# Optimization experiments

Measured on AMD Instinct MI355X. Metric: run time of the kernel, lower is better.

## Reference

```python
import jax, jax.numpy as jnp
from jax import lax
import numpy as np

D_MODEL = 1024
BATCH = 32
SEQ = 256
DEPTH = 2
DEC_BATCH = 4
DEC_SEQ = 1024
PAST_LEN = 256

GRID_W = 64
NA_HEADS = 8
NA_HEAD_DIM = 64
NA_WIDTH = NA_HEADS * NA_HEAD_DIM
NA_WIN_ROWS = 8
NA_WIN_COLS = 16
SSD_HEADS = 16
SSD_HEAD_DIM = 64
SSD_D_INNER = SSD_HEADS * SSD_HEAD_DIM
SSD_GROUPS = 2
SSD_STATE = 128
SSD_CONV = 5
SSD_XBC = SSD_D_INNER + 2 * SSD_GROUPS * SSD_STATE
RET_HEADS = 4
RET_QK_DIM = 256
RET_V_DIM = 512
RET_QK_W = RET_HEADS * RET_QK_DIM
RET_V_W = RET_HEADS * RET_V_DIM
SCAN_CHUNK = 64
FFN_HIDDEN = ((8 * D_MODEL + 3 * 256 - 1) // (3 * 256)) * 256
ROPE_BASE = 10000.0
EPS = 1e-6
L0_SPLITS = (NA_WIDTH, 2 * NA_WIDTH, 3 * NA_WIDTH, 3 * NA_WIDTH + SSD_D_INNER,
             3 * NA_WIDTH + SSD_D_INNER + SSD_XBC)
L0_IN = 3 * NA_WIDTH + SSD_D_INNER + SSD_XBC + 2 * SSD_HEADS
L0_MIX = NA_WIDTH + SSD_D_INNER
L1_SPLITS = (RET_QK_W, 2 * RET_QK_W, 2 * RET_QK_W + RET_V_W)
L1_IN = 2 * RET_QK_W + 2 * RET_V_W


F32 = jnp.float32


def rmsnorm(x, w):
    x32 = x.astype(F32)
    y = x32 * lax.rsqrt(jnp.mean(x32 * x32, axis=-1, keepdims=True) + EPS)
    return (y * w.astype(F32)).astype(x.dtype)


def adaln(cond, mod_w, mod_b):
    mod = jax.nn.silu(cond) @ mod_w + mod_b
    if mod.ndim == 2:
        mod = mod[:, None, :]
    return jnp.split(mod, 6, axis=-1)


def swiglu(h, w1, w3, w2):
    return (jax.nn.silu(h @ w1) * (h @ w3)) @ w2


def axial_rope(x):
    l, dh = x.shape[1], x.shape[-1]
    t = jnp.arange(l)
    row = (t // GRID_W).astype(F32)
    col = (t % GRID_W).astype(F32)
    half = dh // 2
    freqs = ROPE_BASE ** (-jnp.arange(0, half, 2, dtype=F32) / half)
    ang = jnp.concatenate([row[:, None] * freqs, col[:, None] * freqs], axis=-1)
    cos, sin = jnp.cos(ang)[:, None, :], jnp.sin(ang)[:, None, :]
    xr = x.astype(F32).reshape(x.shape[:-1] + (dh // 2, 2))
    x1, x2 = xr[..., 0], xr[..., 1]
    out = jnp.stack([x1 * cos - x2 * sin, x1 * sin + x2 * cos], axis=-1)
    return out.reshape(x.shape).astype(x.dtype)


def chunked_scan(q, k, v, log_a, s0):
    b, l, h, dk = q.shape
    dv = v.shape[-1]
    nc = l // SCAN_CHUNK

    def to_chunks(t):
        return jnp.moveaxis(t.astype(F32).reshape((b, nc, SCAN_CHUNK) + t.shape[2:]), 1, 0)

    lower = jnp.tril(jnp.ones((SCAN_CHUNK, SCAN_CHUNK), bool))[None, :, :, None]

    def step(s, inp):
        qi, ki, vi, ai = inp
        cs = jnp.cumsum(ai, axis=1)
        diff = cs[:, :, None, :] - cs[:, None, :, :]
        decay = jnp.exp(jnp.where(lower, diff, -jnp.inf))
        scores = jnp.einsum('bihd,bjhd->bijh', qi, ki) * decay
        y = jnp.einsum('bijh,bjhe->bihe', scores, vi)
        y = y + jnp.einsum('bihd,bhde->bihe', qi * jnp.exp(cs)[..., None], s)
        tail = jnp.exp(cs[:, -1:, :] - cs)
        s_new = (jnp.exp(cs[:, -1, :])[:, :, None, None] * s
                 + jnp.einsum('bjhd,bjhe->bhde', ki * tail[..., None], vi))
        return s_new, y

    s_fin, ys = lax.scan(step, s0.astype(F32), (to_chunks(q), to_chunks(k), to_chunks(v), to_chunks(log_a)))
    return jnp.moveaxis(ys, 0, 1).reshape(b, l, h, dv), s_fin


def bidir_scan(q, k, v_f, v_b, a_f, a_b, s0):
    flip = lambda t: jnp.flip(t, axis=1)
    y_f, s_f = chunked_scan(q, k, v_f, a_f, s0[:, 0])
    y_b, s_b = chunked_scan(flip(q), flip(k), flip(v_b), flip(a_b), s0[:, 1])
    return y_f + flip(y_b), jnp.stack([s_f, s_b], axis=1)


def depthwise_conv(x, w, b):
    pad = SSD_CONV // 2
    out = lax.conv_general_dilated(x, w[:, None, :].astype(x.dtype), window_strides=(1,),
                                   padding=[(pad, pad)], dimension_numbers=('NWC', 'WIO', 'NWC'),
                                   feature_group_count=x.shape[-1])
    return out + b


def ssd_mixer(z, xbc, dt_raw, conv_w, conv_b, a_log, dt_bias, d_skip, norm_w, s0):
    b, l, _ = z.shape
    xbc = jax.nn.silu(depthwise_conv(xbc, conv_w, conv_b)).astype(F32)
    xs, bs, cs = jnp.split(xbc, (SSD_D_INNER, SSD_D_INNER + SSD_GROUPS * SSD_STATE), axis=-1)
    rep = SSD_HEADS // SSD_GROUPS
    xh = xs.reshape(b, l, SSD_HEADS, SSD_HEAD_DIM)
    bh = jnp.repeat(bs.reshape(b, l, SSD_GROUPS, SSD_STATE), rep, axis=2)
    ch = jnp.repeat(cs.reshape(b, l, SSD_GROUPS, SSD_STATE), rep, axis=2)
    dt = jax.nn.softplus(dt_raw.astype(F32) + dt_bias.astype(F32))
    log_a = dt * (-jnp.exp(a_log.astype(F32)))
    y, s_fin = bidir_scan(ch, bh, xh * dt[:, :, 0, :, None], xh * dt[:, :, 1, :, None],
                          log_a[:, :, 0], log_a[:, :, 1], s0)
    y = y + d_skip.astype(F32)[:, None] * xh
    y = y.reshape(b, l, SSD_D_INNER) * jax.nn.silu(z.astype(F32))
    yg = y.reshape(b, l, SSD_GROUPS, SSD_D_INNER // SSD_GROUPS)
    yg = yg * lax.rsqrt(jnp.mean(yg * yg, axis=-1, keepdims=True) + EPS)
    return yg.reshape(b, l, SSD_D_INNER) * norm_w.astype(F32), s_fin


def na_context(q, k, v):
    s = jnp.einsum('blhd,bmhd->bhlm', q, k).astype(F32) * NA_HEAD_DIM ** -0.5
    p = jax.nn.softmax(s, axis=-1).astype(v.dtype)
    return jnp.einsum('bhlm,bmhd->blhd', p, v)


def na_latent(q, k, v, k_ctx, v_ctx, rel_bias):
    b, l, h, d = q.shape
    rows = l // GRID_W
    wr = min(NA_WIN_ROWS, rows)
    r = jnp.arange(rows)
    r0 = jnp.clip(r - wr // 2, 0, rows - wr)
    band_rows = r0[:, None] + jnp.arange(wr)
    kg = k.reshape(b, rows, GRID_W, h, d)[:, band_rows]
    vg = v.reshape(b, rows, GRID_W, h, d)[:, band_rows]
    qg = q.reshape(b, rows, GRID_W, h, d)
    scale = NA_HEAD_DIM ** -0.5
    s_loc = jnp.einsum('brchd,brswhd->bhrcsw', qg, kg).astype(F32) * scale
    col = jnp.arange(GRID_W)
    c0 = jnp.clip(col - NA_WIN_COLS // 2, 0, GRID_W - NA_WIN_COLS)
    col_in = (col[None, :] >= c0[:, None]) & (col[None, :] < c0[:, None] + NA_WIN_COLS)
    dr_idx = band_rows - r[:, None] + NA_WIN_ROWS - 1
    dc_idx = jnp.clip(col[None, :] - col[:, None] + NA_WIN_COLS - 1, 0, 2 * NA_WIN_COLS - 2)
    bias = rel_bias.astype(F32)[:, dr_idx[:, None, :, None], dc_idx[None, :, None, :]]
    s_loc = jnp.where(col_in[:, None, :], s_loc + bias[None], -jnp.inf)
    s_ctx = jnp.einsum('brchd,bmhd->bhrcm', qg, k_ctx).astype(F32) * scale
    n_loc = wr * GRID_W
    s_all = jnp.concatenate([s_loc.reshape(b, h, rows, GRID_W, n_loc), s_ctx], axis=-1)
    p = jax.nn.softmax(s_all, axis=-1).astype(v.dtype)
    p_loc = p[..., :n_loc].reshape(b, h, rows, GRID_W, wr, GRID_W)
    out = (jnp.einsum('bhrcsw,brswhd->brchd', p_loc, vg)
           + jnp.einsum('bhrcm,bmhd->brchd', p[..., n_loc:], v_ctx))
    return out.reshape(b, l, h, d)


def even_mixer(h, w_in, w_out, na_bias, conv_w, conv_b, a_log, dt_bias, d_skip, norm_w, cache):
    b, l, _ = h.shape
    q, k, v, z, xbc, dt_raw = jnp.split(h @ w_in, L0_SPLITS, axis=-1)
    heads = lambda t: t.reshape(b, l, NA_HEADS, NA_HEAD_DIM)
    q, k, v = heads(q), heads(k), heads(v)
    if cache is None:
        att = na_context(q, k, v)
        s0 = jnp.zeros((b, 2, SSD_HEADS, SSD_STATE, SSD_HEAD_DIM), F32)
    else:
        k_ctx, v_ctx, s0 = cache
        att = na_latent(q, k, v, k_ctx, v_ctx, na_bias)
    ssd, s_fin = ssd_mixer(z, xbc, dt_raw.reshape(b, l, 2, SSD_HEADS), conv_w, conv_b,
                           a_log, dt_bias, d_skip, norm_w, s0)
    mixed = jnp.concatenate([att.reshape(b, l, NA_WIDTH), ssd.astype(h.dtype)], axis=-1)
    return mixed @ w_out, (k, v, s_fin)


def odd_mixer(h, w_in, w_out, ret_decay, ret_norm_w, cache):
    b, l, _ = h.shape
    q, k, v, g = jnp.split(h @ w_in, L1_SPLITS, axis=-1)
    q = q.reshape(b, l, RET_HEADS, RET_QK_DIM)
    k = k.reshape(b, l, RET_HEADS, RET_QK_DIM) * RET_QK_DIM ** -0.5
    v = v.reshape(b, l, RET_HEADS, RET_V_DIM)
    if cache is None:
        s0 = jnp.zeros((b, 2, RET_HEADS, RET_QK_DIM, RET_V_DIM), F32)
    else:
        q, k, s0 = axial_rope(q), axial_rope(k), cache
    log_g = jax.nn.log_sigmoid(ret_decay.astype(F32))
    a_f = jnp.broadcast_to(log_g[0], (b, l, RET_HEADS))
    a_b = jnp.broadcast_to(log_g[1], (b, l, RET_HEADS))
    y, s_fin = bidir_scan(q, k, v, v, a_f, a_b, s0)
    y = y * lax.rsqrt(jnp.mean(y * y, axis=-1, keepdims=True) + EPS)
    y = y.reshape(b, l, RET_V_W) * ret_norm_w.astype(F32) * jax.nn.silu(g.astype(F32))
    return y.astype(h.dtype) @ w_out, s_fin


def block(x, cond, mixer, norm1_w, norm2_w, mod_w, mod_b, w1, w3, w2):
    sh1, sc1, g1, sh2, sc2, g2 = adaln(cond, mod_w, mod_b)
    out, aux = mixer(rmsnorm(x, norm1_w) * (1 + sc1) + sh1)
    x = x + g1 * out
    x = x + g2 * swiglu(rmsnorm(x, norm2_w) * (1 + sc2) + sh2, w1, w3, w2)
    return x, aux


def setup_inputs(seed: int = 0) -> dict:
    key = jax.random.key(seed)
    ks = iter(jax.random.split(key, 64))
    D = D_MODEL
    nrm = lambda shape, scale: jax.random.normal(next(ks), shape, F32) * scale
    uni = lambda shape, lo, hi: jax.random.uniform(next(ks), shape, F32, lo, hi)
    inp = {}
    inp['x_prompt'] = nrm((BATCH, SEQ, D), 1.0)
    inp['x_sample'] = nrm((DEC_BATCH, DEC_SEQ, D), 1.0)
    inp['cache_l0_na_k'] = nrm((DEC_BATCH, PAST_LEN, NA_HEADS, NA_HEAD_DIM), 1.0)
    inp['cache_l0_na_v'] = nrm((DEC_BATCH, PAST_LEN, NA_HEADS, NA_HEAD_DIM), 1.0)
    inp['state_l0_ssd'] = nrm((DEC_BATCH, 2, SSD_HEADS, SSD_STATE, SSD_HEAD_DIM), 0.1)
    inp['state_l1_ret'] = nrm((DEC_BATCH, 2, RET_HEADS, RET_QK_DIM, RET_V_DIM), 0.1)
    inp['c'] = nrm((DEC_BATCH, D), 1.0)
    inp['c_ctx'] = nrm((D,), 1.0)
    inp['l0_norm1_w'] = 1.0 + nrm((D,), 0.02)
    inp['l0_norm2_w'] = 1.0 + nrm((D,), 0.02)
    inp['l0_mod_w'] = nrm((D, 6 * D), 0.5 * D ** -0.5)
# ... rest of the reference not shown
```

## Files before the change

kernel.hip:

```cpp
#include <hip/hip_runtime.h>
#include <hip/hip_cooperative_groups.h>
#include <cstdio>
#include <cstdint>
namespace cg = cooperative_groups;

#ifndef N_SPLIT
#define N_SPLIT 0
#endif

#define LAS __attribute__((address_space(3)))
typedef unsigned short bf16_t;
typedef short bf16x8 __attribute__((ext_vector_type(8)));
typedef float f32x4 __attribute__((ext_vector_type(4)));
typedef unsigned u32x4 __attribute__((ext_vector_type(4)));
typedef unsigned u32x2 __attribute__((ext_vector_type(2)));

constexpr int T = 12288, TC = 8192, DM = 1024;
constexpr int NTHR = 512;
constexpr int LDS_BYTES = 163840;
constexpr int LDS_XB_OFF = LDS_BYTES - 16;
constexpr int FFN = 2816;

constexpr size_t al256(size_t x) { return (x + 255) & ~(size_t)255; }
constexpr size_t O_CTL   = 0;
constexpr size_t O_MOD   = 16384;
constexpr size_t O_W0IN  = al256(O_MOD + 2 * 5 * 6144 * 4);
constexpr size_t O_W0OUT = O_W0IN + (size_t)4352 * 1024 * 2;
constexpr size_t O_W0UP  = O_W0OUT + (size_t)1024 * 1536 * 2;
constexpr size_t O_W0DN  = O_W0UP + (size_t)5632 * 1024 * 2;
constexpr size_t O_W1IN  = O_W0DN + (size_t)1024 * 2816 * 2;
constexpr size_t O_W1OUT = O_W1IN + (size_t)6144 * 1024 * 2;
constexpr size_t O_W1UP  = O_W1OUT + (size_t)1024 * 2048 * 2;
constexpr size_t O_W1DN  = O_W1UP + (size_t)5632 * 1024 * 2;
constexpr size_t O_CK    = O_W1DN + (size_t)1024 * 2816 * 2;
constexpr size_t O_CVT   = O_CK + (size_t)4 * 256 * 512 * 2;
constexpr size_t O_H     = O_CVT + (size_t)4 * 512 * 256 * 2;
constexpr size_t O_XA    = O_H + (size_t)T * 1024 * 2;
constexpr size_t O_Q0    = O_XA + (size_t)T * 1024 * 4;
constexpr size_t O_K0    = O_Q0 + (size_t)T * 512 * 2;
constexpr size_t O_V0T   = O_K0 + (size_t)T * 512 * 2;
constexpr size_t O_Z     = O_V0T + (size_t)T * 512 * 2;
constexpr size_t O_XBC   = O_Z + (size_t)T * 1024 * 2;
constexpr size_t O_DT    = O_XBC + (size_t)T * 1536 * 2;
constexpr size_t O_XC    = O_DT + (size_t)T * 32 * 4;
constexpr size_t O_XT    = O_XC + (size_t)T * 1536 * 2;
constexpr size_t O_YS    = O_XT + (size_t)1280 * T * 2;
constexpr size_t O_MIX   = O_YS + (size_t)2 * T * 1024 * 2;
constexpr size_t O_HID   = O_MIX + (size_t)T * 1536 * 2;
constexpr size_t O_QR    = O_HID + (size_t)T * 2816 * 2;
constexpr size_t O_KR    = O_QR + (size_t)T * 1024 * 2;
constexpr size_t O_KRT   = O_KR + (size_t)T * 1024 * 2;
constexpr size_t O_VRT   = O_KRT + (size_t)T * 1024 * 2;
constexpr size_t O_GR    = O_VRT + (size_t)T * 2048 * 2;
constexpr size_t O_YR    = O_GR + (size_t)T * 2048 * 2;
constexpr size_t O_RG    = O_YR + (size_t)2 * T * 2048 * 2;
constexpr size_t O_GP    = O_RG + (size_t)T * 2048 * 2;
constexpr size_t WS_END  = O_GP + (size_t)192 * 4 * 16 * 256 * 4;

constexpr size_t OUT_Y = 0, OUT_K = (size_t)T * 1024, OUT_V = OUT_K + (size_t)TC * 512, OUT_SSD = OUT_V + (size_t)TC * 512,
                 OUT_RET = OUT_SSD + (size_t)32 * 2 * 16 * 128 * 64;

struct Params { const float* in[36]; float* out; unsigned char* ws; int ph_lo, ph_hi; };

typedef float f32x2 __attribute__((ext_vector_type(2)));
typedef __bf16 nbf16x2 __attribute__((ext_vector_type(2)));
__device__ __forceinline__ unsigned cvt_pk_bf16(float lo, float hi) { const f32x2 v = {lo, hi}; const nbf16x2 b = __builtin_convertvector(v, nbf16x2); return __builtin_bit_cast(unsigned, b); }
__device__ __forceinline__ bf16_t f2bf(float x) { return (bf16_t)(cvt_pk_bf16(x, 0.f) & 0xffffu); }
__device__ __forceinline__ float bf_lo(unsigned w) { return __uint_as_float(w << 16); }
__device__ __forceinline__ float bf_hi(unsigned w) { return __uint_as_float(w & 0xffff0000u); }
__device__ __forceinline__ float bf2f(bf16_t b) { return __uint_as_float((unsigned)b << 16); }
__device__ __forceinline__ LAS unsigned char* opq(LAS unsigned char* p) { asm volatile("" : "+v"(p)); return p; }
__device__ __forceinline__ void unpack8(u32x4 w, float (&x)[8]) { x[0] = bf_lo(w.x); x[1] = bf_hi(w.x); x[2] = bf_lo(w.y); x[3] = bf_hi(w.y); x[4] = bf_lo(w.z); x[5] = bf_hi(w.z); x[6] = bf_lo(w.w); x[7] = bf_hi(w.w); }
__device__ __forceinline__ float siluf(float x) { return x * __builtin_amdgcn_rcpf(1.f + __expf(-x)); }
__device__ __forceinline__ float softplusf(float x) { return x > 20.f ? x : log1pf(__expf(x)); }
__device__ __forceinline__ bf16x8 as_bf16x8(u32x4 v) { return __builtin_bit_cast(bf16x8, v); }
__device__ __forceinline__ f32x4 mfma16(bf16x8 a, bf16x8 b, f32x4 c) { return __builtin_amdgcn_mfma_f32_16x16x32_bf16(a, b, c, 0, 0, 0); }
__device__ __forceinline__ float wave_sum(float v) {
#pragma unroll
    for (int o = 32; o >= 1; o >>= 1) v += __shfl_xor(v, o);
    return v;
}

constexpr int BM = 256, BK = 64, HALF = 128, HTB = HALF * BK * 2;
__device__ __forceinline__ int lds_byte(int r, int c) { const int st = (r >> 4) * 2 + (c >> 5), rr = r & 15, cc = c & 31, ob = rr * 64 + cc * 2; return st * 1024 + (ob ^ (((ob >> 9) & 1) << 5)); }
__device__ __forceinline__ void stage_rc(int b, int& R, int& C) { const int st = b / 1024, sb = b % 1024, swz = sb ^ (((sb >> 9) & 1) << 5); R = (st >> 1) * 16 + swz / 64; C = (st & 1) * 32 + (swz % 64) / 2; }

__device__ __forceinline__ bool tile_of(int L, int nM, int nN, int& pm, int& pn) {
    const int nwg = nM * nN; if (L >= nwg) return false;
    int wgid = L; { const int q = nwg / 8, r = nwg % 8, xcd = wgid % 8, off = wgid / 8; wgid = (xcd < r ? xcd * (q + 1) : r * (q + 1) + (xcd - r) * q) + off; }
    const int nig = 8 * nN, gid = wgid / nig, fm = gid * 8, gsz = (nM - fm) < 8 ? (nM - fm) : 8;
    pm = fm + ((wgid % nig) % gsz); pn = (wgid % nig) / gsz; return true;
}

template <class Epi>
__device__ __forceinline__ void gemm_tile(LAS unsigned char* lds, const bf16_t* __restrict__ A, const bf16_t* __restrict__ Bt, const int K, const int brow, const int bcol, const Epi& epi) {
    const int tid = threadIdx.x, wid = __builtin_amdgcn_readfirstlane(tid >> 6), lane = tid & 63, wr = wid >> 2, wc = wid & 3, fr = lane & 15, fq = lane >> 4;
    unsigned voff[2], voffB[2];
#pragma unroll
    for (int i = 0; i < 2; ++i) { int R, C; stage_rc(tid * 16 + i * 8192, R, C); voff[i] = (unsigned)(R * K + C) * 2u;
        const int rho = R & 31, Rb = (R & ~31) + 8 * ((rho & 15) >> 2) + 4 * (rho >> 4) + (rho & 3); voffB[i] = (unsigned)(Rb * K + C) * 2u; }
    const unsigned ldsw = (unsigned)wid * 1024u;
    const int aoff = lds_byte(wr * 64 + fr, fq * 8), boff = lds_byte(wc * 32 + fr, fq * 8);
    const char* cA = (const char*)(A + (size_t)brow * K); const char* cB = (const char*)(Bt + (size_t)bcol * K);
    const size_t kstep = (size_t)BK * 2, hstep = (size_t)HALF * K * 2;
#define SA(b, h) (((b) * 2 + (h)) * HTB)
#define SB(b, h) ((4 + (b) * 2 + (h)) * HTB)
#define STAGE(bufoff, gbase) do { _Pragma("unroll") for (int _i = 0; _i < 2; ++_i) \
        __builtin_amdgcn_global_load_lds((const unsigned*)((gbase) + ((bufoff) >= 4 * HTB ? voffB[_i] : voff[_i])), (LAS unsigned*)(lds + (bufoff) + ldsw + _i * 8192), 16, 0, 0); } while (0)
#define LDA(dst, b, h) do { _Pragma("unroll") for (int m = 0; m < 4; ++m) _Pragma("unroll") for (int k = 0; k < 2; ++k) dst[m][k] = *(const LAS bf16x8*)(lds + SA(b, h) + aoff + m * 2048 + k * 1024); } while (0)
#define LDB(dst, b, h) do { _Pragma("unroll") for (int n = 0; n < 2; ++n) _Pragma("unroll") for (int k = 0; k < 2; ++k) dst[n][k] = *(const LAS bf16x8*)(lds + SB(b, h) + boff + n * 2048 + k * 1024); } while (0)
#define MMA(ai, bj, At, Bt_) do { __builtin_amdgcn_s_setprio(1); _Pragma("unroll") for (int m = 0; m < 4; ++m) _Pragma("unroll") for (int n = 0; n < 2; ++n) _Pragma("unroll") for (int k = 0; k < 2; ++k) \
        acc[ai][bj][m][n] = __builtin_amdgcn_mfma_f32_16x16x32_bf16(Bt_[n][k], At[m][k], acc[ai][bj][m][n], 0, 0, 0); __builtin_amdgcn_s_setprio(0); } while (0)
#define WAIT_V(n) asm volatile("s_waitcnt vmcnt(" #n ")" ::: "memory")
#define WAIT_L(n) asm volatile("s_waitcnt lgkmcnt(" #n ")" ::: "memory")
#define BAR __builtin_amdgcn_s_barrier()
#define SCHED __builtin_amdgcn_sched_barrier(0)
    f32x4 acc[2][2][4][2];
#pragma unroll
    for (int a = 0; a < 2; ++a)
#pragma unroll
        for (int b = 0; b < 2; ++b)
#pragma unroll
            for (int m = 0; m < 4; ++m)
#pragma unroll
                for (int n = 0; n < 2; ++n) acc[a][b][m][n] = (f32x4){0.f, 0.f, 0.f, 0.f};
    bf16x8 At[4][2], B0[2][2], B1[2][2];
    const int nt = K / BK;
    STAGE(SB(0, 0), cB); STAGE(SA(0, 0), cA); STAGE(SB(0, 1), cB + hstep); STAGE(SA(0, 1), cA + hstep);
    if (wr == 1) BAR;
    WAIT_V(4); BAR;
    STAGE(SB(1, 0), cB + kstep); STAGE(SA(1, 0), cA + kstep); STAGE(SB(1, 1), cB + hstep + kstep);
    WAIT_V(6); BAR;
    for (int t = 0; t < nt - 2; t += 2) {
        const char* a1 = cA + (size_t)(t + 1) * kstep; const char* a2 = cA + (size_t)(t + 2) * kstep; const char* b2 = cB + (size_t)(t + 2) * kstep;
        const char* a3 = a2 + kstep; const char* b3 = b2 + kstep;
        LDB(B0, 0, 0); SCHED; LDA(At, 0, 0); STAGE(SA(1, 1), a1 + hstep);
        WAIT_L(8); BAR; WAIT_L(0); MMA(0, 0, At, B0); BAR; SCHED;
        LDB(B1, 0, 1); STAGE(SB(0, 0), b2);
        BAR; WAIT_L(0); MMA(0, 1, At, B1); BAR;
        LDA(At, 0, 1); STAGE(SA(0, 0), a2);
        BAR; WAIT_L(0); MMA(1, 0, At, B0); BAR; SCHED;
        STAGE(SB(0, 1), b2 + hstep);
        WAIT_V(6); BAR; MMA(1, 1, At, B1); BAR;
        LDB(B0, 1, 0); SCHED; LDA(At, 1, 0); STAGE(SA(0, 1), a2 + hstep);
        WAIT_L(8); BAR; WAIT_L(0); MMA(0, 0, At, B0); BAR; SCHED;
        LDB(B1, 1, 1); STAGE(SB(1, 0), b3);
        BAR; WAIT_L(0); MMA(0, 1, At, B1); BAR;
        LDA(At, 1, 1); STAGE(SA(1, 0), a3);
        BAR; WAIT_L(0); MMA(1, 0, At, B0); BAR; SCHED;
        STAGE(SB(1, 1), b3 + hstep);
        WAIT_V(6); BAR; MMA(1, 1, At, B1); BAR;
    }
    { const char* a1 = cA + (size_t)(nt - 1) * kstep;
      LDB(B0, 0, 0); LDA(At, 0, 0); STAGE(SA(1, 1), a1 + hstep);
// ... 209 lines not shown
__device__ __forceinline__ void conv_phase(const Params& p, LAS unsigned char* lds) {
    unsigned char* ws = p.ws; const bf16_t* XBC = (const bf16_t*)(ws + O_XBC); bf16_t* XC = (bf16_t*)(ws + O_XC); bf16_t* XT = (bf16_t*)(ws + O_XT);
    const float* cw = p.in[15]; const float* cb = p.in[16];
    const int tid = threadIdx.x; LAS bf16_t* tl = (LAS bf16_t*)lds;
    for (int it = blockIdx.x; it < 96 * 24; it += gridDim.x) {
        const int tt = it / 24, ct = it % 24, tok0 = tt * 128, c0 = ct * 64;
        const int L = tok0 < TC ? 256 : 1024, ts0 = tok0 < TC ? (tok0 & 255) : ((tok0 - TC) & 1023);
        const int tp = (tid >> 3) * 2, cg_ = (tid & 7) * 8, tok = tok0 + tp, ts = ts0 + tp, ch = c0 + cg_;
        u32x4 rw[6];
#pragma unroll
        for (int k = 0; k < 6; ++k) { const int tsk = ts + k - 2; rw[k] = (u32x4){0u, 0u, 0u, 0u}; if (tsk >= 0 && tsk < L) rw[k] = *(const u32x4*)(XBC + (size_t)(tok + k - 2) * 1536 + ch); }
        float a0[8], a1[8];
        { const f32x4 b0 = *(const f32x4*)(cb + ch), b1 = *(const f32x4*)(cb + ch + 4);
#pragma unroll
          for (int e = 0; e < 4; ++e) { a0[e] = b0[e]; a0[e + 4] = b1[e]; a1[e] = b0[e]; a1[e + 4] = b1[e]; } }
#pragma unroll
        for (int k = 0; k < 5; ++k) { const f32x4 w0 = *(const f32x4*)(cw + k * 1536 + ch), w1 = *(const f32x4*)(cw + k * 1536 + ch + 4);
            float x0[8], x1[8]; unpack8(rw[k], x0); unpack8(rw[k + 1], x1);
#pragma unroll
            for (int e = 0; e < 8; ++e) { const float wv = e < 4 ? w0[e] : w1[e - 4]; a0[e] += wv * x0[e]; a1[e] += wv * x1[e]; } }
#pragma unroll
        for (int e = 0; e < 8; ++e) { a0[e] = siluf(a0[e]); a1[e] = siluf(a1[e]); }
        u32x4 o0, o1; o0.x = cvt_pk_bf16(a0[0], a0[1]); o0.y = cvt_pk_bf16(a0[2], a0[3]); o0.z = cvt_pk_bf16(a0[4], a0[5]); o0.w = cvt_pk_bf16(a0[6], a0[7]);
        o1.x = cvt_pk_bf16(a1[0], a1[1]); o1.y = cvt_pk_bf16(a1[2], a1[3]); o1.z = cvt_pk_bf16(a1[4], a1[5]); o1.w = cvt_pk_bf16(a1[6], a1[7]);
        *(u32x4*)(XC + (size_t)tok * 1536 + ch) = o0; *(u32x4*)(XC + (size_t)(tok + 1) * 1536 + ch) = o1;
        if (ct < 20) {
#pragma unroll
            for (int e = 0; e < 8; ++e) *(LAS unsigned*)(tl + (cg_ + e) * 136 + tp) = cvt_pk_bf16(a0[e], a1[e]);
            __syncthreads();
#pragma unroll
            for (int q = 0; q < 2; ++q) { const int pid = q * NTHR + tid, chl = pid >> 4, tg = (pid & 15) * 8;
                const u32x4 w = *(const LAS u32x4*)(tl + chl * 136 + tg);
                *(u32x4*)(XT + (size_t)(c0 + chl) * T + tok0 + tg) = w; }
            __syncthreads();
        }
    }
}

struct NaState { float m, l; f32x4 o[4]; };
struct NaChunk { const bf16_t* kb; const bf16_t* vtb; size_t ldv; const LAS float* biasrow; int kc0; bool local; int tile;   };
__device__ __forceinline__ void na_load(const NaChunk& ch, int fr, int fq, bf16x8 (&kf)[2][2], u32x4 (&vw)[4]) {
#pragma unroll
    for (int t = 0; t < 2; ++t)
#pragma unroll
        for (int ks = 0; ks < 2; ++ks) kf[t][ks] = *(const bf16x8*)(ch.kb + (size_t)(16 * t + fr) * 512 + ks * 32 + fq * 8);
#pragma unroll
    for (int dt = 0; dt < 4; ++dt) { const bf16_t* vp = ch.vtb + (size_t)(dt * 16 + fr) * ch.ldv + 4 * fq;
        const u32x2 lo = *(const u32x2*)vp, hi = *(const u32x2*)(vp + 16); vw[dt].x = lo.x; vw[dt].y = lo.y; vw[dt].z = hi.x; vw[dt].w = hi.y; }
}
__device__ __forceinline__ void na_compute(NaState& st, const bf16x8 (&qf)[2], const bf16x8 (&kf)[2][2], const u32x4 (&vw)[4], const NaChunk& ch, int fq, int qc) {
    f32x4 s[2];
#pragma unroll
    for (int t = 0; t < 2; ++t) { s[t] = (f32x4){0.f, 0.f, 0.f, 0.f};
#pragma unroll
        for (int ks = 0; ks < 2; ++ks) s[t] = mfma16(kf[t][ks], qf[ks], s[t]); }
    if (ch.local) {
        const int c0 = min(max(qc - 8, 0), 48);
#pragma unroll
        for (int t = 0; t < 2; ++t)
#pragma unroll
            for (int j = 0; j < 4; ++j) { const int kc = ch.kc0 + 16 * t + 4 * fq + j; const bool ok = kc >= c0 && kc < c0 + 16; const int dc = min(max(kc - qc + 15, 0), 30);
                s[t][j] = ok ? s[t][j] + ch.biasrow[dc] : -INFINITY; }
    }
    float mx = fmaxf(fmaxf(fmaxf(s[0][0], s[0][1]), fmaxf(s[0][2], s[0][3])), fmaxf(fmaxf(s[1][0], s[1][1]), fmaxf(s[1][2], s[1][3])));
    mx = fmaxf(mx, __shfl_xor(mx, 16)); mx = fmaxf(mx, __shfl_xor(mx, 32));
    const float mn = fmaxf(st.m, mx), alpha = __expf(st.m - mn); st.m = mn;
    float ps = 0.f;
#pragma unroll
    for (int t = 0; t < 2; ++t)
#pragma unroll
        for (int j = 0; j < 4; ++j) { s[t][j] = __expf(s[t][j] - mn); ps += s[t][j]; }
    st.l = st.l * alpha + ps;
    u32x4 pw; pw.x = cvt_pk_bf16(s[0][0], s[0][1]); pw.y = cvt_pk_bf16(s[0][2], s[0][3]); pw.z = cvt_pk_bf16(s[1][0], s[1][1]); pw.w = cvt_pk_bf16(s[1][2], s[1][3]);
    const bf16x8 pf = as_bf16x8(pw);
#pragma unroll
    for (int dt = 0; dt < 4; ++dt) st.o[dt] = mfma16(as_bf16x8(vw[dt]), pf, st.o[dt] * alpha);
}
__device__ __forceinline__ void na_phase(const Params& p, LAS unsigned char* lds) {
    unsigned char* ws = p.ws; const bf16_t* Q0 = (const bf16_t*)(ws + O_Q0); const bf16_t* K0 = (const bf16_t*)(ws + O_K0); const bf16_t* V0T = (const bf16_t*)(ws + O_V0T);
    const bf16_t* CK = (const bf16_t*)(ws + O_CK); const bf16_t* CVT = (const bf16_t*)(ws + O_CVT); bf16_t* MIX = (bf16_t*)(ws + O_MIX); const float* nb = p.in[14];
    const int lane = threadIdx.x & 63, fr = lane & 15, fq = lane >> 4, gw = blockIdx.x * 8 + (threadIdx.x >> 6), nwv = gridDim.x * 8;
    LAS float* lnb = (LAS float*)(lds + 20480);
    for (int u = threadIdx.x; u < 8 * 465; u += NTHR) lnb[u] = nb[u];
    constexpr int WOFF = 40960, WRS = 2064;
    const bool has_dt = (int)blockIdx.x * 8 + 7 >= 1024 && (int)blockIdx.x * 8 - 1024 < T / 16;
    if (has_dt) { const bf16_t* W = (const bf16_t*)(ws + O_W0IN) + (size_t)4096 * 1024;
#pragma unroll
        for (int q = 0; q < 8; ++q) { const int pid = q * NTHR + threadIdx.x, row = pid >> 7, c8 = pid & 127; *(LAS u32x4*)(lds + WOFF + row * WRS + c8 * 16) = *(const u32x4*)(W + (size_t)row * 1024 + c8 * 8); } }
    __syncthreads();
    { const bf16_t* H = (const bf16_t*)(ws + O_H); float* DT = (float*)(ws + O_DT);
      LAS unsigned char* const wb = opq(lds + WOFF + fr * WRS + fq * 16);
      for (int it = gw - 1024; it >= 0 && it < T / 16; it += nwv) {
          f32x4 d0 = (f32x4){0.f, 0.f, 0.f, 0.f}, d1 = d0;
#pragma unroll
          for (int kb = 0; kb < 4; ++kb) {
              bf16x8 hf[8]; __builtin_amdgcn_sched_barrier(0);
#pragma unroll
              for (int ks = 0; ks < 8; ++ks) hf[ks] = *(const bf16x8*)(H + (size_t)(it * 16 + fr) * 1024 + (kb * 8 + ks) * 32 + fq * 8);
#pragma unroll
              for (int ks = 0; ks < 8; ++ks) { const int k = kb * 8 + ks;
                  const bf16x8 w0 = *(const LAS bf16x8*)(wb + k * 64), w1 = *(const LAS bf16x8*)(wb + 16 * WRS + k * 64);
                  d0 = mfma16(w0, hf[ks], d0); d1 = mfma16(w1, hf[ks], d1); } }
          *(f32x4*)(DT + (size_t)(it * 16 + fr) * 32 + 4 * fq) = d0; *(f32x4*)(DT + (size_t)(it * 16 + fr) * 32 + 16 + 4 * fq) = d1; } }
    const int bx = blockIdx.x, wv = threadIdx.x >> 6;
    for (int k = 0; k < 2; ++k) {
        int it;
        if (gridDim.x != 256) { it = gw * 2 + k; if (gw * 2 + k >= 3072) break; if (gw >= 512 && k == 0) { } it = (gw < 1024) ? (k ? -1 : gw) : 1024 + 2 * (gw - 1024) + k; if (it < 0) break; }
        else if (bx < 128) { if (k) break; const int q = (bx >> 3) * 8 + wv; it = ((q >> 5) << 8) | ((bx & 7) << 5) | (q & 31); }
        else { const int j = bx - 128, x = j & 7, idx = (j >> 3) * 16 + wv * 2 + k; it = 1024 + (((4 * x + (idx >> 6)) << 6) | (idx & 63)); }
        if (it >= 1024 + 2048) break;
        NaState st[2];
#pragma unroll
        for (int u = 0; u < 2; ++u) { st[u].m = -INFINITY; st[u].l = 0.f;
#pragma unroll
            for (int d = 0; d < 4; ++d) st[u].o[d] = (f32x4){0.f, 0.f, 0.f, 0.f}; }
        bf16x8 qf[2][2]; int qtok0, h, b, r = 0, qc0 = 0, NC = 8; const bool lat = it < 1024;
        if (lat) { b = it >> 8; h = (it >> 5) & 7; r = (it >> 1) & 15; qc0 = (it & 1) * 32; qtok0 = TC + b * 1024 + r * 64 + qc0 + fr; NC = 24; }
        else { const int u = it - 1024; b = u >> 6; h = (u >> 3) & 7; qtok0 = b * 256 + (u & 7) * 32 + fr; }
        const int r0 = min(max(r - 4, 0), 8);
#pragma unroll
        for (int u = 0; u < 2; ++u)
#pragma unroll
            for (int ks = 0; ks < 2; ++ks) qf[u][ks] = *(const bf16x8*)(Q0 + (size_t)(qtok0 + 16 * u) * 512 + h * 64 + ks * 32 + fq * 8);
        auto get = [&](int c) { NaChunk ch; ch.biasrow = lnb; ch.kc0 = 0; ch.local = false; ch.tile = -1;
            if (!lat) { const int ktok = b * 256 + c * 32; ch.kb = K0 + (size_t)ktok * 512 + h * 64; ch.vtb = V0T + (size_t)(h * 64) * T + ktok; ch.ldv = T; }
            else if (c < 8) { ch.kb = CK + (size_t)(b * 256 + c * 32) * 512 + h * 64; ch.vtb = CVT + (size_t)(b * 512 + h * 64) * 256 + c * 32; ch.ldv = 256; }
            else {
                const int l = c - 8, s_ = l >> 1, u = l & 1, br = r0 + s_, ct = qc0 + 16 * u, kc0 = min(min(max(ct - 8, 0), 48), 32), ktok = TC + b * 1024 + br * 64 + kc0;
                ch.kb = K0 + (size_t)ktok * 512 + h * 64; ch.vtb = V0T + (size_t)(h * 64) * T + ktok; ch.ldv = T; ch.biasrow = lnb + h * 465 + (br - r + 7) * 31; ch.kc0 = kc0; ch.local = true; ch.tile = u; }
            return ch; };
        bf16x8 kfa[2][2], kfb[2][2], kfc[2][2]; u32x4 vwa[4], vwb[4], vwc[4];
        { const NaChunk c0_ = get(0), c1_ = get(1); na_load(c0_, fr, fq, kfa, vwa); na_load(c1_, fr, fq, kfb, vwb); }
        auto step = [&](const bf16x8 (&kfx)[2][2], const u32x4 (&vwx)[4], bf16x8 (&kfy)[2][2], u32x4 (&vwy)[4], int c) {
            if (c + 2 < NC) { const NaChunk n2 = get(c + 2); na_load(n2, fr, fq, kfy, vwy); }
            const NaChunk cur = get(c);
            if (cur.tile != 1) na_compute(st[0], qf[0], kfx, vwx, cur, fq, qc0 + fr);
            if (cur.tile != 0) na_compute(st[1], qf[1], kfx, vwx, cur, fq, qc0 + 16 + fr);
        };
        for (int c = 0; c < NC; c += 3) {
            step(kfa, vwa, kfc, vwc, c);
            if (c + 1 < NC) step(kfb, vwb, kfa, vwa, c + 1);
            if (c + 2 < NC) step(kfc, vwc, kfb, vwb, c + 2);
        }
#pragma unroll
        for (int u = 0; u < 2; ++u) { float l = st[u].l; l += __shfl_xor(l, 16); l += __shfl_xor(l, 32); const float inv = 1.f / l;
#pragma unroll
            for (int dt = 0; dt < 4; ++dt) st_bf16x4(MIX + (size_t)(qtok0 + 16 * u) * 1536 + h * 64 + dt * 16 + 4 * fq, st[u].o[dt] * inv); }
    }
}

template <int DK, bool SSD, int DV, bool GPRE>
__device__ __forceinline__ void scan_item(LAS unsigned char* lds, const bf16_t* Qg, const bf16_t* Kg, int ldqk, const bf16_t* KTg, const bf16_t* VTg, int tok0, int nch, int dir,
                          const float* s0, float* sfin, int ldS, bf16_t* Y, int ldy, const float* DTp, float dtb, float aneg, const float* GPh  ) {
    constexpr int NKS = DK / 32, RS = DK * 2 + 16, TS = 144, NPT = DV / 16, NPW = NPT / 2  , NPI = NPT / 4  ;
    constexpr int OQ = 1024, OK_ = OQ + 64 * RS, OKT = GPRE ? OK_ : OK_ + 64 * RS, OVT = OKT + DK * TS, OS = OVT + DV * TS;
    static_assert(OS + DV * RS <= LDS_XB_OFF, "scan LDS budget");
    constexpr int NPQ = 64 * DK / 8 / NTHR, NPKT = DK * 8 / NTHR, NPV = DV * 8 / NTHR, C8 = DK / 8, NPK = GPRE ? 0 : NPQ;
    LAS float* le = (LAS float*)lds; LAS float* ldtv = le + 64; LAS float* ldtt = le + 128; LAS float* lE = le + 192;
    const int tid = threadIdx.x, wid = __builtin_amdgcn_readfirstlane(tid >> 6), lane = tid & 63, fr = lane & 15, fq = lane >> 4;
    const int it = wid & 3, ph = wid >> 2, i = it * 16 + fr;
    constexpr int RPQ = NTHR / C8;
    LAS unsigned char* const qb = opq(lds + OQ + i * RS + fq * 16);
    LAS unsigned char* const kb_ = opq(lds + OK_ + fr * RS + fq * 16);
    LAS unsigned char* const zb = opq(lds + OS + (NPW * ph * 16 + fr) * RS + fq * 16);
    LAS unsigned char* const ktb = opq(lds + OKT + (ph * NKS * 16 + fr) * TS + fq * 16);
    LAS unsigned char* const vyb = opq(lds + OVT + (NPW * ph * 16 + fr) * TS + fq * 8);
    LAS unsigned char* const vsb = opq(lds + OVT + (it * 16 + fr) * TS + fq * 16);
    LAS unsigned char* const stb = opq(lds + OS + (it * 16 + 4 * fq) * RS + (ph * NKS * 16 + fr) * 2);
    LAS unsigned char* const cqb = opq(lds + OQ + (tid / C8) * RS + (tid % C8) * 16);
    LAS unsigned char* const ckb = opq(lds + OK_ + (tid / C8) * RS + (tid % C8) * 16);
    LAS unsigned char* const cktb = opq(lds + OKT + (tid >> 3) * TS + (tid & 7) * 16);
    LAS unsigned char* const cvb = opq(lds + OVT + (tid >> 3) * TS + (tid & 7) * 16);
    u32x4 pf[NPQ + NPK + NPKT + NPV]; f32x4 gcur[4];
    auto issue = [&](int tokc) {
        int t_ = tid; asm volatile("" : "+v"(t_));
#pragma unroll
        for (int q = 0; q < NPQ; ++q) { const int pid = q * NTHR + t_, row = pid / C8, c8 = pid % C8;
            pf[q] = *(const u32x4*)(Qg + (size_t)(tokc + row) * ldqk + c8 * 8); if (!GPRE) pf[NPQ + q] = *(const u32x4*)(Kg + (size_t)(tokc + row) * ldqk + c8 * 8); }
#pragma unroll
        for (int q = 0; q < NPKT; ++q) { const int pid = q * NTHR + t_, n = pid >> 3, tg = pid & 7; pf[NPQ + NPK + q] = *(const u32x4*)(KTg + (size_t)n * T + tokc + tg * 8); }
#pragma unroll
        for (int q = 0; q < NPV; ++q) { const int pid = q * NTHR + t_, pr = pid >> 3, tg = pid & 7; pf[NPQ + NPK + NPKT + q] = *(const u32x4*)(VTg + (size_t)pr * T + tokc + tg * 8); }
    };
    auto issue_g = [&](int tokc) {
#pragma unroll
        for (int jt = 0; jt < 4; ++jt) if (dir ? (jt >= it) : (jt <= it)) gcur[jt] = *(const f32x4*)(GPh + ((size_t)((tokc >> 6) * 4 * 16 + it * 4 + jt) * 64 + lane) * 4);
    };
    auto commit = [&]() {
#pragma unroll
        for (int q = 0; q < NPQ; ++q) { *(LAS u32x4*)(cqb + q * RPQ * RS) = pf[q]; if (!GPRE) *(LAS u32x4*)(ckb + q * RPQ * RS) = pf[NPQ + q]; }
#pragma unroll
        for (int q = 0; q < NPKT; ++q) *(LAS u32x4*)(cktb + q * 64 * TS) = pf[NPQ + NPK + q];
#pragma unroll
        for (int q = 0; q < NPV; ++q) *(LAS u32x4*)(cvb + q * 64 * TS) = pf[NPQ + NPK + NPKT + q];
    };
    const bool oddl = fr & 1;
    LAS unsigned char* const stb2 = opq(stb + (oddl ? 2 * RS - 2 : 0));
    auto put_state = [&](const f32x4 (&sacc)[NPI][NKS]) {
#pragma unroll
        for (int pi = 0; pi < NPI; ++pi)
#pragma unroll
            for (int q = 0; q < NKS; ++q) { const f32x4 a = sacc[pi][q];
                const float s0_ = oddl ? a[0] : a[2], s1_ = oddl ? a[1] : a[3];
                const float r0_ = __int_as_float(__builtin_amdgcn_update_dpp(0, __float_as_int(s0_), 0xB1, 0xF, 0xF, true));
                const float r1_ = __int_as_float(__builtin_amdgcn_update_dpp(0, __float_as_int(s1_), 0xB1, 0xF, 0xF, true));
                const unsigned w0 = oddl ? cvt_pk_bf16(r0_, a[2]) : cvt_pk_bf16(a[0], r0_), w1 = oddl ? cvt_pk_bf16(r1_, a[3]) : cvt_pk_bf16(a[1], r1_);
                *(LAS unsigned*)(stb2 + (pi * 64) * RS + q * 32) = w0; *(LAS unsigned*)(stb2 + (pi * 64 + 1) * RS + q * 32) = w1; }
    };
    issue(tok0 + (dir ? nch - 1 : 0) * 64);
    float dtraw = 0.f;
    if (SSD && wid == 0) dtraw = DTp[(size_t)(tok0 + (dir ? nch - 1 : 0) * 64 + lane) * 32];
    f32x4 sacc[NPI][NKS];
#pragma unroll
    for (int pi = 0; pi < NPI; ++pi)
#pragma unroll
        for (int q = 0; q < NKS; ++q) { const int nt = ph * NKS + q, ptl = it + 4 * pi;
            sacc[pi][q] = s0 ? *(const f32x4*)(s0 + (size_t)(nt * 16 + fr) * ldS + ptl * 16 + 4 * fq) : (f32x4){0.f, 0.f, 0.f, 0.f}; }
    put_state(sacc);
#pragma unroll
    for (int jt = 0; jt < 4; ++jt) gcur[jt] = (f32x4){0.f, 0.f, 0.f, 0.f};
    if (GPRE) issue_g(tok0 + (dir ? nch - 1 : 0) * 64);
    commit();
    for (int cc = 0; cc < nch; ++cc) {
        const int c = dir ? nch - 1 - cc : cc, tokc = tok0 + c * 64;
        const bool has_next = cc + 1 < nch; const int tokn = tok0 + (dir ? c - 1 : c + 1) * 64;
        if (!GPRE && has_next) issue(tokn);
        if (wid == 0) {
            float dt = 1.f, a = aneg;
            if (SSD) { dt = softplusf(dtraw + dtb); a = dt * aneg; if (has_next) dtraw = DTp[(size_t)(tokn + lane) * 32]; }
            float cs = a;
#pragma unroll
            for (int o = 1; o < 64; o <<= 1) { const float v = __shfl_up(cs, o); if (lane >= o) cs += v; }
            const float tot = __shfl(cs, 63), e = dir ? (tot - cs + a) : cs;
            le[lane] = e; ldtv[lane] = dt; ldtt[lane] = dt * __expf(tot - e); if (lane == 0) lE[0] = tot;
        }
        __syncthreads();
        const float ei = le[i];
        bf16x8 qf[NKS];
        if (!GPRE) {
#pragma unroll
            for (int ks = 0; ks < NKS; ++ks) qf[ks] = *(const LAS bf16x8*)(qb + ks * 64);
        }
        unsigned pw[2][4];
#pragma unroll
        for (int jt = 0; jt < 4; ++jt) {
            const bool tv = dir ? (jt >= it) : (jt <= it);
            f32x4 g = (f32x4){0.f, 0.f, 0.f, 0.f};
            if (tv) {
                if (GPRE) g = gcur[jt];
                else {
#pragma unroll
                    for (int ks = 0; ks < NKS; ++ks) { const bf16x8 kf = *(const LAS bf16x8*)(kb_ + jt * 16 * RS + ks * 64); g = mfma16(kf, qf[ks], g); }
                }
                const f32x4 ej = *(const LAS f32x4*)(le + jt * 16 + 4 * fq);
#pragma unroll
                for (int j = 0; j < 4; ++j) { const int jj = jt * 16 + 4 * fq + j; const bool ok = dir ? (jj >= i) : (jj <= i); g[j] = ok ? g[j] * __expf(ei - ej[j]) : 0.f; }
            }
            pw[jt >> 1][(jt & 1) * 2] = cvt_pk_bf16(g[0], g[1]); pw[jt >> 1][(jt & 1) * 2 + 1] = cvt_pk_bf16(g[2], g[3]);
        }
        if (GPRE && has_next) { issue_g(tokn); issue(tokn); }
        const float ex = __expf(ei);
        f32x4 ya[NPW], za[NPW];
#pragma unroll
        for (int pp = 0; pp < NPW; ++pp) {
            const int pt = NPW * ph + pp; ya[pp] = (f32x4){0.f, 0.f, 0.f, 0.f}; za[pp] = (f32x4){0.f, 0.f, 0.f, 0.f};
#pragma unroll
            for (int k2 = 0; k2 < 2; ++k2) {
                const bool skip = dir ? (2 * k2 + 1 < it) : (2 * k2 > it);
                if (!skip) {
                    const LAS unsigned char* vp = vyb + pp * 16 * TS + k2 * 64;
                    u32x2 lo = *(const LAS u32x2*)vp, hi = *(const LAS u32x2*)(vp + 32);
                    if (SSD) { const int j0 = 32 * k2 + 4 * fq; const f32x4 d0 = *(const LAS f32x4*)(ldtv + j0), d1 = *(const LAS f32x4*)(ldtv + j0 + 16);
                        lo.x = cvt_pk_bf16(bf_lo(lo.x) * d0[0], bf_hi(lo.x) * d0[1]); lo.y = cvt_pk_bf16(bf_lo(lo.y) * d0[2], bf_hi(lo.y) * d0[3]);
                        hi.x = cvt_pk_bf16(bf_lo(hi.x) * d1[0], bf_hi(hi.x) * d1[1]); hi.y = cvt_pk_bf16(bf_lo(hi.y) * d1[2], bf_hi(hi.y) * d1[3]); }
                    u32x4 vw; vw.x = lo.x; vw.y = lo.y; vw.z = hi.x; vw.w = hi.y;
                    u32x4 pfr; pfr.x = pw[k2][0]; pfr.y = pw[k2][1]; pfr.z = pw[k2][2]; pfr.w = pw[k2][3];
                    ya[pp] = mfma16(as_bf16x8(vw), as_bf16x8(pfr), ya[pp]);
                }
            }
        }
#pragma unroll
        for (int ks = 0; ks < NKS; ++ks) {
            const bf16x8 qk = GPRE ? *(const LAS bf16x8*)(qb + ks * 64) : qf[ks];
#pragma unroll
            for (int pp = 0; pp < NPW; ++pp) { const bf16x8 sf = *(const LAS bf16x8*)(zb + pp * 16 * RS + ks * 64); za[pp] = mfma16(sf, qk, za[pp]); }
        }
#pragma unroll
        for (int pp = 0; pp < NPW; ++pp) st_bf16x4(Y + (size_t)(tokc + i) * ldy + (NPW * ph + pp) * 16 + 4 * fq, ya[pp] + za[pp] * ex);
        {
            const float eE = __expf(lE[0]);
            bf16x8 vs[NPI][2];
#pragma unroll
            for (int pi = 0; pi < NPI; ++pi)
#pragma unroll
                for (int k2 = 0; k2 < 2; ++k2) { const u32x4 w = *(const LAS u32x4*)(vsb + pi * 64 * TS + k2 * 64); const int j0 = k2 * 32 + fq * 8;
                    const f32x4 t0 = *(const LAS f32x4*)(ldtt + j0), t1 = *(const LAS f32x4*)(ldtt + j0 + 4); u32x4 o;
                    o.x = cvt_pk_bf16(bf_lo(w.x) * t0[0], bf_hi(w.x) * t0[1]); o.y = cvt_pk_bf16(bf_lo(w.y) * t0[2], bf_hi(w.y) * t0[3]);
                    o.z = cvt_pk_bf16(bf_lo(w.z) * t1[0], bf_hi(w.z) * t1[1]); o.w = cvt_pk_bf16(bf_lo(w.w) * t1[2], bf_hi(w.w) * t1[3]);
                    vs[pi][k2] = as_bf16x8(o); }
#pragma unroll
            for (int q = 0; q < NKS; ++q) { const int nt = ph * NKS + q;
                bf16x8 kt[2];
#pragma unroll
                for (int k2 = 0; k2 < 2; ++k2) kt[k2] = *(const LAS bf16x8*)(ktb + q * 16 * TS + k2 * 64);
#pragma unroll
                for (int pi = 0; pi < NPI; ++pi) { sacc[pi][q] = sacc[pi][q] * eE;
#pragma unroll
                    for (int k2 = 0; k2 < 2; ++k2) sacc[pi][q] = mfma16(vs[pi][k2], kt[k2], sacc[pi][q]); }
                if (GPRE && (q & 1)) __builtin_amdgcn_sched_barrier(0);
            }
        }
        __syncthreads();
        if (has_next) {
            put_state(sacc);
            commit();
        }
    }
    if (sfin) {
// ... 253 lines not shown
```

Measured before the change: 1.490 ms.

## Precompute per-chunk decay tables up front and read dt weights from global

In the scan, the per-chunk decay cumsum, dt and tail-weight tables are now computed for all chunks before the chunk loop, spread across all eight waves, and kept in a per-chunk LDS table. This removes the serial wave-0 prefix scan from every chunk iteration. Separately, the neighbourhood-attention phase's dt projection no longer stages its weight tile in LDS. It loads W fragments straight from global memory with a simpler unrolled loop, dropping the staging and its barrier at the cost of more global or cache traffic per MFMA.

```diff
diff --git a/kernel.hip b/kernel.hip
--- a/kernel.hip
+++ b/kernel.hip
@@ -69,7 +69,6 @@
 __device__ __forceinline__ float bf_lo(unsigned w) { return __uint_as_float(w << 16); }
 __device__ __forceinline__ float bf_hi(unsigned w) { return __uint_as_float(w & 0xffff0000u); }
 __device__ __forceinline__ float bf2f(bf16_t b) { return __uint_as_float((unsigned)b << 16); }
-__device__ __forceinline__ LAS unsigned char* opq(LAS unsigned char* p) { asm volatile("" : "+v"(p)); return p; }
 __device__ __forceinline__ void unpack8(u32x4 w, float (&x)[8]) { x[0] = bf_lo(w.x); x[1] = bf_hi(w.x); x[2] = bf_lo(w.y); x[3] = bf_hi(w.y); x[4] = bf_lo(w.z); x[5] = bf_hi(w.z); x[6] = bf_lo(w.w); x[7] = bf_hi(w.w); }
 __device__ __forceinline__ float siluf(float x) { return x * __builtin_amdgcn_rcpf(1.f + __expf(-x)); }
 __device__ __forceinline__ float softplusf(float x) { return x > 20.f ? x : log1pf(__expf(x)); }
@@ -445,25 +444,14 @@
     const int lane = threadIdx.x & 63, fr = lane & 15, fq = lane >> 4, gw = blockIdx.x * 8 + (threadIdx.x >> 6), nwv = gridDim.x * 8;
     LAS float* lnb = (LAS float*)(lds + 20480);
     for (int u = threadIdx.x; u < 8 * 465; u += NTHR) lnb[u] = nb[u];
-    constexpr int WOFF = 40960, WRS = 2064;
-    const bool has_dt = (int)blockIdx.x * 8 + 7 >= 1024 && (int)blockIdx.x * 8 - 1024 < T / 16;
-    if (has_dt) { const bf16_t* W = (const bf16_t*)(ws + O_W0IN) + (size_t)4096 * 1024;
-#pragma unroll
-        for (int q = 0; q < 8; ++q) { const int pid = q * NTHR + threadIdx.x, row = pid >> 7, c8 = pid & 127; *(LAS u32x4*)(lds + WOFF + row * WRS + c8 * 16) = *(const u32x4*)(W + (size_t)row * 1024 + c8 * 8); } }
     __syncthreads();
-    { const bf16_t* H = (const bf16_t*)(ws + O_H); float* DT = (float*)(ws + O_DT);
-      LAS unsigned char* const wb = opq(lds + WOFF + fr * WRS + fq * 16);
+    { const bf16_t* H = (const bf16_t*)(ws + O_H); const bf16_t* W = (const bf16_t*)(ws + O_W0IN) + (size_t)4096 * 1024; float* DT = (float*)(ws + O_DT);
       for (int it = gw - 1024; it >= 0 && it < T / 16; it += nwv) {
           f32x4 d0 = (f32x4){0.f, 0.f, 0.f, 0.f}, d1 = d0;
-#pragma unroll
-          for (int kb = 0; kb < 4; ++kb) {
-              bf16x8 hf[8]; __builtin_amdgcn_sched_barrier(0);
-#pragma unroll
-              for (int ks = 0; ks < 8; ++ks) hf[ks] = *(const bf16x8*)(H + (size_t)(it * 16 + fr) * 1024 + (kb * 8 + ks) * 32 + fq * 8);
-#pragma unroll
-              for (int ks = 0; ks < 8; ++ks) { const int k = kb * 8 + ks;
-                  const bf16x8 w0 = *(const LAS bf16x8*)(wb + k * 64), w1 = *(const LAS bf16x8*)(wb + 16 * WRS + k * 64);
-                  d0 = mfma16(w0, hf[ks], d0); d1 = mfma16(w1, hf[ks], d1); } }
+#pragma unroll 8
+          for (int ks = 0; ks < 32; ++ks) { const bf16x8 hf = *(const bf16x8*)(H + (size_t)(it * 16 + fr) * 1024 + ks * 32 + fq * 8);
+              const bf16x8 w0 = *(const bf16x8*)(W + (size_t)fr * 1024 + ks * 32 + fq * 8), w1 = *(const bf16x8*)(W + (size_t)(16 + fr) * 1024 + ks * 32 + fq * 8);
+              d0 = mfma16(w0, hf, d0); d1 = mfma16(w1, hf, d1); }
           *(f32x4*)(DT + (size_t)(it * 16 + fr) * 32 + 4 * fq) = d0; *(f32x4*)(DT + (size_t)(it * 16 + fr) * 32 + 16 + 4 * fq) = d1; } }
     const int bx = blockIdx.x, wv = threadIdx.x >> 6;
     for (int k = 0; k < 2; ++k) {
@@ -512,6 +500,7 @@
     }
 }
 
+__device__ __forceinline__ LAS unsigned char* opq(LAS unsigned char* p) { asm volatile("" : "+v"(p)); return p; }
 template <int DK, bool SSD, int DV, bool GPRE>
 __device__ __forceinline__ void scan_item(LAS unsigned char* lds, const bf16_t* Qg, const bf16_t* Kg, int ldqk, const bf16_t* KTg, const bf16_t* VTg, int tok0, int nch, int dir,
                           const float* s0, float* sfin, int ldS, bf16_t* Y, int ldy, const float* DTp, float dtb, float aneg, const float* GPh  ) {
@@ -519,7 +508,8 @@
     constexpr int OQ = 1024, OK_ = OQ + 64 * RS, OKT = GPRE ? OK_ : OK_ + 64 * RS, OVT = OKT + DK * TS, OS = OVT + DV * TS;
     static_assert(OS + DV * RS <= LDS_XB_OFF, "scan LDS budget");
     constexpr int NPQ = 64 * DK / 8 / NTHR, NPKT = DK * 8 / NTHR, NPV = DV * 8 / NTHR, C8 = DK / 8, NPK = GPRE ? 0 : NPQ;
-    LAS float* le = (LAS float*)lds; LAS float* ldtv = le + 64; LAS float* ldtt = le + 128; LAS float* lE = le + 192;
+    constexpr int TAB_OFF = SSD ? OS + DV * RS : 0, TAB_F = 208;
+    static_assert(!SSD || TAB_OFF + 16 * TAB_F * 4 <= LDS_XB_OFF, "scan table budget");
     const int tid = threadIdx.x, wid = __builtin_amdgcn_readfirstlane(tid >> 6), lane = tid & 63, fr = lane & 15, fq = lane >> 4;
     const int it = wid & 3, ph = wid >> 2, i = it * 16 + fr;
     constexpr int RPQ = NTHR / C8;
@@ -571,8 +561,16 @@
                 *(LAS unsigned*)(stb2 + (pi * 64) * RS + q * 32) = w0; *(LAS unsigned*)(stb2 + (pi * 64 + 1) * RS + q * 32) = w1; }
     };
     issue(tok0 + (dir ? nch - 1 : 0) * 64);
-    float dtraw = 0.f;
-    if (SSD && wid == 0) dtraw = DTp[(size_t)(tok0 + (dir ? nch - 1 : 0) * 64 + lane) * 32];
+    for (int c = wid; c < (SSD ? nch : 1); c += 8) {
+        float dt = 1.f, a = aneg;
+        if (SSD) { dt = softplusf(DTp[(size_t)(tok0 + c * 64 + lane) * 32] + dtb); a = dt * aneg; }
+        float cs = a;
+#pragma unroll
+        for (int o = 1; o < 64; o <<= 1) { const float v = __shfl_up(cs, o); if (lane >= o) cs += v; }
+        const float tot = __shfl(cs, 63), e = dir ? (tot - cs + a) : cs;
+        LAS float* tb = (LAS float*)(lds + TAB_OFF) + c * TAB_F;
+        tb[lane] = e; tb[64 + lane] = dt; tb[128 + lane] = dt * __expf(tot - e); if (lane == 0) tb[192] = tot;
+    }
     f32x4 sacc[NPI][NKS];
 #pragma unroll
     for (int pi = 0; pi < NPI; ++pi)
@@ -588,15 +586,7 @@
         const int c = dir ? nch - 1 - cc : cc, tokc = tok0 + c * 64;
         const bool has_next = cc + 1 < nch; const int tokn = tok0 + (dir ? c - 1 : c + 1) * 64;
         if (!GPRE && has_next) issue(tokn);
-        if (wid == 0) {
-            float dt = 1.f, a = aneg;
-            if (SSD) { dt = softplusf(dtraw + dtb); a = dt * aneg; if (has_next) dtraw = DTp[(size_t)(tokn + lane) * 32]; }
-            float cs = a;
-#pragma unroll
-            for (int o = 1; o < 64; o <<= 1) { const float v = __shfl_up(cs, o); if (lane >= o) cs += v; }
-            const float tot = __shfl(cs, 63), e = dir ? (tot - cs + a) : cs;
-            le[lane] = e; ldtv[lane] = dt; ldtt[lane] = dt * __expf(tot - e); if (lane == 0) lE[0] = tot;
-        }
+        LAS float* const le = (LAS float*)(lds + TAB_OFF) + (SSD ? c : 0) * TAB_F; LAS float* const ldtv = le + 64; LAS float* const ldtt = le + 128; LAS float* const lE = le + 192;
         __syncthreads();
         const float ei = le[i];
         bf16x8 qf[NKS];
```

Measured after the change: 1.478 ms. Within noise of the previous version (-0.8%).
